# Performance work log

Hardware: AMD Instinct MI355X
Metric: run time of the kernel (lower is better)

Reference implementation:

```python
import math
import jax, jax.numpy as jnp
from jax import lax

D_MODEL = 1024
BATCH = 8
SEQ = 8192
DEPTH = 2

GRID_W = 64
CTX_LEN = 256
N_HEADS = 8
N_KV_HEADS = 2
HEAD_DIM = D_MODEL // N_HEADS
GQA_GROUP = N_HEADS // N_KV_HEADS
ROPE_THETA = 10000.0
Q_BLOCK = 128
Q_W = N_HEADS * HEAD_DIM
KV_W = N_KV_HEADS * HEAD_DIM
HY_WIDTH = D_MODEL
HY_SHORT = 3
HY_EMB = 33
HY_BANDS = (HY_EMB - 1) // 2
HY_FILTER_HIDDEN = 64
HY_TARGET = 1e-2
HY_FAST_PCT = 0.3
HY_SLOW_PCT = 1.5
HY_MAX_DECAY = math.log(HY_TARGET) / HY_FAST_PCT
HY_MIN_DECAY = math.log(HY_TARGET) / HY_SLOW_PCT
HY_SHIFT = 0.05
POOL_WIDTH = D_MODEL
POOL_WINDOWS = (2, 4, 8, 16)
POOL_GROUP = POOL_WIDTH // len(POOL_WINDOWS)
N_BRANCH = 3
D_FF = -(-8 * D_MODEL // (3 * 256)) * 256
DN_ALPHA = (2 * DEPTH) ** 0.25
DN_BETA = (8 * DEPTH) ** -0.25
EPS = 1e-6

C_Q = 0
C_K = C_Q + Q_W
C_V = C_K + KV_W
C_HY = C_V + KV_W
C_POOL = C_HY + 3 * HY_WIDTH
C_GATE = C_POOL + POOL_WIDTH
IN_WIDTH = C_GATE + N_BRANCH * D_MODEL


def layer_norm(x, g, b):
    xf = x.astype(jnp.float32)
    mu = jnp.mean(xf, axis=-1, keepdims=True)
    var = jnp.mean(jnp.square(xf - mu), axis=-1, keepdims=True)
    return ((xf - mu) * lax.rsqrt(var + EPS) * g + b).astype(x.dtype)


def rms_norm(x, g):
    xf = x.astype(jnp.float32)
    y = xf * lax.rsqrt(jnp.mean(jnp.square(xf), axis=-1, keepdims=True) + EPS)
    return (y * g).astype(x.dtype)


def axial_rope(x, rows, cols):
    half = HEAD_DIM // 2
    quarter = half // 2
    inv = jnp.power(ROPE_THETA, -jnp.arange(quarter, dtype=jnp.float32) / quarter)

    def rot(xh, pos):
        ang = pos.astype(jnp.float32)[:, None] * inv[None, :]
        cos = jnp.cos(ang)[None, :, None, :]
        sin = jnp.sin(ang)[None, :, None, :]
        a, b = xh[..., :quarter], xh[..., quarter:]
        return jnp.concatenate([a * cos - b * sin, b * cos + a * sin], axis=-1)

    xf = x.astype(jnp.float32)
    return jnp.concatenate([rot(xf[..., :half], rows), rot(xf[..., half:], cols)], axis=-1).astype(x.dtype)


def queries(p, q_norm_g):
    B, L = p.shape[0], p.shape[1]
    return rms_norm(p[..., C_Q:C_K].reshape(B, L, N_HEADS, HEAD_DIM), q_norm_g)


def kv_heads(pkv, k_norm_g):
    B, L = pkv.shape[0], pkv.shape[1]
    k = rms_norm(pkv[..., :KV_W].reshape(B, L, N_KV_HEADS, HEAD_DIM), k_norm_g)
    v = pkv[..., KV_W:].reshape(B, L, N_KV_HEADS, HEAD_DIM)
    return k, v


def block_attention(q, k, v):
    B, Lq = q.shape[0], q.shape[1]
    nb = Lq // Q_BLOCK
    qb = q.reshape(B, nb, Q_BLOCK, N_KV_HEADS, GQA_GROUP, HEAD_DIM).transpose(1, 0, 2, 3, 4, 5)
    kf = k.astype(jnp.float32)
    vf = v.astype(jnp.float32)
    scale = HEAD_DIM ** -0.5

    def one_block(qi):
        s = jnp.einsum('bqkgd,btkd->bkgqt', qi.astype(jnp.float32), kf) * scale
        pr = jax.nn.softmax(s, axis=-1)
        return jnp.einsum('bkgqt,btkd->bqkgd', pr, vf)

    o = lax.map(one_block, qb)
    return o.transpose(1, 0, 2, 3, 4, 5).reshape(B, Lq, Q_W).astype(q.dtype)


def hyena_kernel(L, w1, b1, freq, w2, b2, w3):
    f32 = jnp.float32
    t_idx = jnp.arange(L, dtype=f32)
    t01 = t_idx / max(L - 1, 1)
    bands = jnp.linspace(1e-4, HY_BANDS - 1, HY_BANDS, dtype=f32)
    ang = (2.0 * math.pi / L) * t_idx[:, None] * bands[None, :]
    feats = jnp.concatenate([t01[:, None], jnp.cos(ang), -jnp.sin(ang)], axis=-1)
    h = jnp.sin(freq * (feats @ w1 + b1))
    h = jnp.sin(freq * (h @ w2 + b2))
    h = (h @ w3).astype(f32)
    deltas = jnp.abs(jnp.linspace(HY_MIN_DECAY, HY_MAX_DECAY, HY_WIDTH, dtype=f32))
    window = jnp.exp(-t01[:, None] * deltas[None, :]) + HY_SHIFT
    h_fwd = h[:, :HY_WIDTH] * window
    h_bwd = h[:, HY_WIDTH:] * window
    kern = jnp.concatenate([h_fwd, jnp.zeros((1, HY_WIDTH), f32), h_bwd[:0:-1]], axis=0)
    return kern * lax.rsqrt(jnp.sum(jnp.square(kern), axis=0, keepdims=True) + EPS)


def hyena_mixer(u, lp):
    B, L, _ = u.shape
    pad = HY_SHORT // 2
    up = jnp.pad(u, ((0, 0), (pad, HY_SHORT - 1 - pad), (0, 0)))
    s = lp['hy_conv_b']
    for j in range(HY_SHORT):
        s = s + up[:, j:j + L] * lp['hy_conv_w'][j]
    v, x0, x1 = jnp.split(s, 3, axis=-1)
    z = (v * x1).astype(jnp.float32)
    kern = hyena_kernel(L, lp['hf_w1'], lp['hf_b1'], lp['hf_freq'], lp['hf_w2'], lp['hf_b2'], lp['hf_w3'])
    n = 2 * L
    zf = jnp.fft.rfft(z, n=n, axis=1)
    kf = jnp.fft.rfft(kern, n=n, axis=0)
    y = jnp.fft.irfft(zf * kf[None], n=n, axis=1)[:, :L]
    y = y + z * lp['hy_d'].astype(jnp.float32)
    return (y * x0.astype(jnp.float32)).astype(u.dtype)


def pool_mixer(u, pool_w, pool_scale):
    B, L, C = u.shape
    uf = u.astype(jnp.float32)
    cs = jnp.concatenate([jnp.zeros((B, 1, C), jnp.float32), jnp.cumsum(uf, axis=1)], axis=1)
    t = jnp.arange(L)
    outs = []
    for gi, w in enumerate(POOL_WINDOWS):
        before = w // 2
        after = w - 1 - before
        lo = jnp.clip(t - before, 0, L)
        hi = jnp.clip(t + after + 1, 0, L)
        csg = cs[..., gi * POOL_GROUP:(gi + 1) * POOL_GROUP]
        cnt = (hi - lo).astype(jnp.float32)[None, :, None]
        mean = (csg[:, hi] - csg[:, lo]) / cnt
        outs.append(mean - uf[..., gi * POOL_GROUP:(gi + 1) * POOL_GROUP])
    m = jnp.stack(outs, axis=2)
    y = jnp.einsum('blgc,gcd->blgd', m, pool_w.astype(jnp.float32)).reshape(B, L, C)
    return (y * pool_scale).astype(u.dtype)


def stream_mixer(p, q, k_all, v_all, lp):
    attn = block_attention(q, k_all, v_all)
    hy = hyena_mixer(p[..., C_HY:C_POOL], lp)
    pool = pool_mixer(p[..., C_POOL:C_GATE], lp['pool_w'], lp['pool_scale'])
    gates = jax.nn.sigmoid(p[..., C_GATE:].astype(jnp.float32)).astype(p.dtype)
    wb = lp['w_branch']
    merged = (gates[..., :D_MODEL] * (hy @ wb[0])
              + gates[..., D_MODEL:2 * D_MODEL] * (attn @ wb[1])
              + gates[..., 2 * D_MODEL:] * (pool @ wb[2]))
    return merged @ lp['w_out']


def swiglu(h, lp):
    return (jax.nn.silu(h @ lp['ffn_w1']) * (h @ lp['ffn_w3'])) @ lp['ffn_w2']


def trunk_layer(xl, xc, c, c_ctx, rows, cols, lp, last):
    mod_l = (jax.nn.silu(c) @ lp['w_ada'] + lp['b_ada'])[:, None, :]
    mod_c = jax.nn.silu(c_ctx) @ lp['w_ada'] + lp['b_ada']
    sh1_l, sc1_l, g1_l, sh2_l, sc2_l, g2_l = jnp.split(mod_l, 6, axis=-1)
    sh1_c, sc1_c, g1_c, sh2_c, sc2_c, g2_c = jnp.split(mod_c, 6, axis=-1)

    hl = xl * (1 + sc1_l) + sh1_l
    hc = xc * (1 + sc1_c) + sh1_c
    pl = hl @ lp['w_in']
    if last:
        kc, vc = kv_heads(hc @ lp['w_in'][:, C_K:C_HY], lp['k_norm_g'])
    else:
        pc = hc @ lp['w_in']
        kc, vc = kv_heads(pc[..., C_K:C_HY], lp['k_norm_g'])

    ql = axial_rope(queries(pl, lp['q_norm_g']), rows, cols)
    kl, vl = kv_heads(pl[..., C_K:C_HY], lp['k_norm_g'])
    kl = axial_rope(kl, rows, cols)
    k_all = jnp.concatenate([kc, kl], axis=1)
    v_all = jnp.concatenate([vc, vl], axis=1)
    xl = layer_norm(DN_ALPHA * xl + g1_l * stream_mixer(pl, ql, k_all, v_all, lp), lp['ln1_g'], lp['ln1_b'])
    xl = layer_norm(DN_ALPHA * xl + g2_l * swiglu(xl * (1 + sc2_l) + sh2_l, lp), lp['ln2_g'], lp['ln2_b'])

    if not last:
        qc = queries(pc, lp['q_norm_g'])
        xc = layer_norm(DN_ALPHA * xc + g1_c * stream_mixer(pc, qc, kc, vc, lp), lp['ln1_g'], lp['ln1_b'])
        xc = layer_norm(DN_ALPHA * xc + g2_c * swiglu(xc * (1 + sc2_c) + sh2_c, lp), lp['ln2_g'], lp['ln2_b'])
    return xl, xc


def setup_inputs(seed: int = 0) -> dict:
    key = jax.random.key(seed)
    ks = jax.random.split(key, 32)
    f32 = jnp.float32
    L = DEPTH
    D = D_MODEL

    def nrm(k, shape, s):
        return jax.random.normal(k, shape, f32) * s

    return {
        'x': nrm(ks[0], (BATCH, SEQ, D), 1.0),
        'c': nrm(ks[1], (BATCH, D), 1.0),
        'ctx': nrm(ks[2], (BATCH, CTX_LEN, D), 1.0),
        'c_ctx': nrm(ks[3], (D,), 1.0),
        'w_ada': nrm(ks[4], (L, D, 6 * D), 0.5 * D ** -0.5),
        'b_ada': nrm(ks[5], (L, 6 * D), 0.01),
        'w_in': nrm(ks[6], (L, D, IN_WIDTH), D ** -0.5),
        'q_norm_g': 1.0 + nrm(ks[7], (L, HEAD_DIM), 0.02),
        'k_norm_g': 1.0 + nrm(ks[8], (L, HEAD_DIM), 0.02),
        'hy_conv_w': nrm(ks[9], (L, HY_SHORT, 3 * HY_WIDTH), HY_SHORT ** -0.5),
        'hy_conv_b': nrm(ks[10], (L, 3 * HY_WIDTH), 0.02),
        'hf_w1': nrm(ks[11], (L, HY_EMB, HY_FILTER_HIDDEN), HY_EMB ** -0.5),
        'hf_b1': nrm(ks[12], (L, HY_FILTER_HIDDEN), 0.02),
        'hf_freq': 1.0 + nrm(ks[13], (L, HY_FILTER_HIDDEN), 0.02),
        'hf_w2': nrm(ks[14], (L, HY_FILTER_HIDDEN, HY_FILTER_HIDDEN), HY_FILTER_HIDDEN ** -0.5),
        'hf_b2': nrm(ks[15], (L, HY_FILTER_HIDDEN), 0.02),
        'hf_w3': nrm(ks[16], (L, HY_FILTER_HIDDEN, 2 * HY_WIDTH), HY_FILTER_HIDDEN ** -0.5),
        'hy_d': nrm(ks[17], (L, HY_WIDTH), 0.5),
        'pool_w': nrm(ks[18], (L, len(POOL_WINDOWS), POOL_GROUP, POOL_GROUP), POOL_GROUP ** -0.5),
        'pool_scale': 1.0 + nrm(ks[19], (L, POOL_WIDTH), 0.05),
        'w_branch': nrm(ks[20], (L, N_BRANCH, D, D), D ** -0.5),
        'w_out': nrm(ks[21], (L, D, D), D ** -0.5 * DN_BETA),
        'ln1_g': 1.0 + nrm(ks[22], (L, D), 0.02),
        'ln1_b': nrm(ks[23], (L, D), 0.02),
        'ln2_g': 1.0 + nrm(ks[24], (L, D), 0.02),
        'ln2_b': nrm(ks[25], (L, D), 0.02),
        'ffn_w1': nrm(ks[26], (L, D, D_FF), D ** -0.5),
        'ffn_w3': nrm(ks[27], (L, D, D_FF), D ** -0.5),
        'ffn_w2': nrm(ks[28], (L, D_FF, D), D_FF ** -0.5 * DN_BETA),
    }


def reference(x, c, ctx, c_ctx, w_ada, b_ada, w_in, q_norm_g, k_norm_g, hy_conv_w, hy_conv_b,
              hf_w1, hf_b1, hf_freq, hf_w2, hf_b2, hf_w3, hy_d, pool_w, pool_scale, w_branch, w_out,
              ln1_g, ln1_b, ln2_g, ln2_b, ffn_w1, ffn_w3, ffn_w2):
    n_tok = x.shape[1]
    ROWS = n_tok // GRID_W
    rows = jnp.repeat(jnp.arange(ROWS), GRID_W)
    cols = jnp.tile(jnp.arange(GRID_W), ROWS)
    xl, xc = x, ctx
    for l in range(DEPTH):
# ... rest of the reference not shown
```

## Files before the change

kernel.hip:

```cpp
#include <hip/hip_runtime.h>
#include <hip/hip_cooperative_groups.h>
#include <cstdio>
#include <cstdint>
namespace cg = cooperative_groups;
#ifndef PROBE_SYNC
#define PROBE_SYNC 0
#endif
#ifndef PROBE_FFT
#define PROBE_FFT 0
#endif
#ifndef PROBE_ATT
#define PROBE_ATT 0
#endif
#ifndef PROBE_GEMM
#define PROBE_GEMM 0
#endif
#ifndef PROBE_PREP
#define PROBE_PREP 0
#endif
#ifndef PROBE_EW
#define PROBE_EW 0
#endif
#define GSYNC() do { XcdBarrier xb_; xb_.bar = (unsigned*)(p.ws + OFF_BAR); xb_.x = xb_xcc_id(); xb_.st = (volatile LAS unsigned*)(LAS unsigned char*)(lds + LDS_BYTES - 16); xcd_barrier(xb_); if (PROBE_SYNC) xcd_barrier(xb_); } while (0)

// ... 401 lines not shown
        const float2 uu = cmulc(f2, w1), vv = cmulc(f3, w1), u2 = make_float2(-vv.y, vv.x);
        X[a0] = cadd(f0, uu); X[a2] = csub(f0, uu); X[a1] = cadd(f1, u2); X[a3] = csub(f1, u2);
    }
    __syncthreads();
}
DEVI void r4f(float2& e0, float2& e1, float2& e2, float2& e3, float2 w1, float2 w2) {
    const float2 f0 = cadd(e0, e2), f2 = cmul(csub(e0, e2), w1), f1 = cadd(e1, e3), d13 = csub(e1, e3);
    const float2 f3 = cmul(make_float2(d13.y, -d13.x), w1);
    e0 = cadd(f0, f1); e1 = cmul(csub(f0, f1), w2); e2 = cadd(f2, f3); e3 = cmul(csub(f2, f3), w2);
}
DEVI void r4i(float2& g0, float2& g1, float2& g2, float2& g3, float2 w1, float2 w2) {
    const float2 t = cmulc(g1, w2), f0 = cadd(g0, t), f1 = csub(g0, t), t2 = cmulc(g3, w2), f2 = cadd(g2, t2), f3 = csub(g2, t2);
    const float2 uu = cmulc(f2, w1), vv = cmulc(f3, w1), u2 = make_float2(-vv.y, vv.x);
    g0 = cadd(f0, uu); g2 = csub(f0, uu); g1 = cadd(f1, u2); g3 = csub(f1, u2);
}
template <int LQ> DEVI int r16_sb(int base) {
    if (LQ == 10) return sw(base);
    if (LQ == 6) return base ^ ((base >> 5) & 1);
    return base ^ ((((base >> 6) & 1) * 6) ^ (((base >> 7) & 3) << 3));
}
template <int LQ> DEVI int r16_addr(int sb, int e) {
    if (LQ == 10) return sb + e * 1024;
    if (LQ == 6) return (sb ^ (((e & 1) * 6) ^ (((e >> 1) & 3) << 3))) + 64 * e;
    return sb ^ ((4 * e) ^ (e >> 3));
}
template <int LQ, bool INV, int HALF = 0> DEVI void fft_r16_pass(float2* X, const float2* tab) {
    constexpr int q = 1 << LQ; const int tid = opq_v(threadIdx.x);
#pragma unroll 1
    for (int i = 0; i < 2; ++i) {
        const int g = tid + NTHR * i; const int j = g & (q - 1); const int base = ((g >> LQ) << (LQ + 4)) + j;
        float2 x[16]; const int sb = r16_sb<LQ>(base);
#pragma unroll
        for (int e = 0; e < 16; ++e) x[e] = (HALF == 1 && e >= 8) ? make_float2(0.f, 0.f) : X[r16_addr<LQ>(sb, e)];
        const float2 wb = twid(tab, j << (10 - LQ));
        float2 w[4]; w[0] = wb; w[1] = cmul(wb, make_float2(0.92387953251128674f, -0.38268343236508977f)); w[2] = cmul(wb, make_float2(0.70710678118654752f, -0.70710678118654752f));
        w[3] = cmul(wb, make_float2(0.38268343236508977f, -0.92387953251128674f));
        const float2 wb2 = cmul(wb, wb), w4 = cmul(wb2, wb2), w8 = cmul(w4, w4);
        if (!INV) {
#pragma unroll
            for (int e = 0; e < 4; ++e) r4f(x[e], x[e + 4], x[e + 8], x[e + 12], w[e], cmul(w[e], w[e]));
#pragma unroll
            for (int m = 0; m < 4; ++m) r4f(x[4 * m], x[4 * m + 1], x[4 * m + 2], x[4 * m + 3], w4, w8);
        } else {
#pragma unroll
            for (int m = 0; m < 4; ++m) r4i(x[4 * m], x[4 * m + 1], x[4 * m + 2], x[4 * m + 3], w4, w8);
#pragma unroll
            for (int e = 0; e < 4; ++e) r4i(x[e], x[e + 4], x[e + 8], x[e + 12], w[e], cmul(w[e], w[e]));
        }
#pragma unroll
        for (int e = 0; e < 16; ++e) if (!(HALF == 2 && e >= 8)) X[r16_addr<LQ>(sb, e)] = x[e];
    }
    __syncthreads();
}
DEVI void fft_mid_mul(float2* X, const float2* kfc) {
    const int tid = opq_v(threadIdx.x);
#pragma unroll 1
    for (int ib = 0; ib < 8; ib += 4) {
        f32x4 k01[4], k23[4];
#pragma unroll
        for (int u = 0; u < 4; ++u) { const int base = (tid + NTHR * (ib + u)) * 4; k01[u] = *(const f32x4*)(kfc + base); k23[u] = *(const f32x4*)(kfc + base + 2); }
#pragma unroll
        for (int u = 0; u < 4; ++u) {
            const int base = (tid + NTHR * (ib + u)) * 4;
            const int a0 = sw(base), a1 = sw(base + 1), a2 = sw(base + 2), a3 = sw(base + 3);
            const float2 e0 = X[a0], e1 = X[a1], e2 = X[a2], e3 = X[a3];
            const float2 f0 = cadd(e0, e2), f2 = csub(e0, e2), f1 = cadd(e1, e3), d13 = csub(e1, e3), f3 = make_float2(d13.y, -d13.x);
            const float2 g0 = cmul(cadd(f0, f1), make_float2(k01[u][0], k01[u][1])), g1 = cmul(csub(f0, f1), make_float2(k01[u][2], k01[u][3]));
            const float2 g2 = cmul(cadd(f2, f3), make_float2(k23[u][0], k23[u][1])), g3 = cmul(csub(f2, f3), make_float2(k23[u][2], k23[u][3]));
            const float2 h0 = cadd(g0, g1), h1 = csub(g0, g1), h2 = cadd(g2, g3), h3 = csub(g2, g3), u2 = make_float2(-h3.y, h3.x);
            X[a0] = cadd(h0, h2); X[a2] = csub(h0, h2); X[a1] = cadd(h1, u2); X[a3] = csub(h1, u2);
        }
    }
    __syncthreads();
}
DEVI void fft_fwd(float2* X, const float2* tab) { fft_r16_pass<10, false>(X, tab); fft_r16_pass<6, false>(X, tab); fft_r16_pass<2, false>(X, tab); fft_fwd_pass<0>(X, tab); }
DEVI void fft_inv(float2* X, const float2* tab) { fft_inv_pass<0>(X, tab); fft_r16_pass<2, true>(X, tab); fft_r16_pass<6, true>(X, tab); fft_r16_pass<10, true>(X, tab); }

DEVI float block_sum(float v, float* red) {
    v = wave_sum(v); const int tid = opq_v(threadIdx.x);
    __syncthreads();
    if ((tid & 63) == 0) red[tid >> 6] = v;
    __syncthreads();
    float s = 0.f;
#pragma unroll
    for (int i = 0; i < 8; ++i) s += red[i];
    return s;
}

template <int MAP> DEVI void wt_transpose(const float* src, int K, int N, bf16_t* dst, float* lds, int bid, int nb) {
    const int tid = opq_v(threadIdx.x), ntn = N / 256, ntiles = (K / 64) * ntn;
    for (int tile = bid; tile < ntiles; tile += nb) {
        const int k0 = (tile / ntn) * 64, n0 = (tile % ntn) * 256;
        __syncthreads();
        f32x4 v[8];
#pragma unroll
        for (int ps = 0; ps < 8; ++ps) v[ps] = *(const f32x4*)(src + (size_t)(k0 + (tid >> 6) + 8 * ps) * N + n0 + (tid & 63) * 4);
#pragma unroll
        for (int ps = 0; ps < 8; ++ps) { const int kk = (tid >> 6) + 8 * ps, nn = (tid & 63) * 4;
            lds[kk * 257 + nn] = v[ps][0]; lds[kk * 257 + nn + 1] = v[ps][1]; lds[kk * 257 + nn + 2] = v[ps][2]; lds[kk * 257 + nn + 3] = v[ps][3]; }
        __syncthreads();
#pragma unroll
        for (int ps = 0; ps < 4; ++ps) { const int nn = (tid >> 3) + 64 * ps, k8 = (tid & 7) * 8; float o[8];
#pragma unroll
            for (int i = 0; i < 8; ++i) o[i] = lds[(k8 + i) * 257 + nn];
            const int n = n0 + nn; const int nd = MAP == 0 ? n : (8 * (n >> 2) + (n & 3) + (MAP == 2 ? 4 : 0));
            *(u32x4*)(dst + (size_t)nd * K + k0 + k8) = pack8(o); }
    }
}
DEVI void wpc_job(const float* pool_w, const float* pool_s, const float* wb2, bf16_t* dst, float* lds, int bid, int nb) {
    const int tid = opq_v(threadIdx.x);
    float* sa = lds;
    float* sb = lds + 64 * 257;
    for (int tile = bid; tile < 256; tile += nb) {
        const int g = tile >> 6, c0 = ((tile >> 4) & 3) * 64, e0 = (tile & 15) * 64;
        __syncthreads();
        for (int idx = tid; idx < 64 * 256; idx += NTHR) { const int cc = idx >> 8, d = idx & 255; sa[cc * 257 + d] = pool_w[((size_t)g * 256 + c0 + cc) * 256 + d]; }
        for (int idx = tid; idx < 256 * 64; idx += NTHR) { const int d = idx >> 6, ee = idx & 63; sb[d * 65 + ee] = pool_s[g * 256 + d] * wb2[(size_t)(g * 256 + d) * DM + e0 + ee]; }
        __syncthreads();
        const int ee = tid >> 3, c8 = (tid & 7) * 8; float acc[8];
#pragma unroll
        for (int i = 0; i < 8; ++i) acc[i] = 0.f;
// ... 29 lines not shown
    float* h2 = h1 + 32 * 64;
    const float* w1 = p.in[I_HW1] + (size_t)l * 33 * 64; const float* b1 = p.in[I_HB1] + l * 64; const float* fq = p.in[I_HFREQ] + l * 64;
    const float* w2 = p.in[I_HW2] + (size_t)l * 64 * 64; const float* b2 = p.in[I_HB2] + l * 64; const float* w3 = p.in[I_HW3] + (size_t)l * 64 * 2048;
    const float inv_lm1 = 1.f / (float)(L - 1);
    for (int unit = bid; unit < L / 32; unit += nb) {
        const int t0 = unit * 32;
        __syncthreads();
        for (int idx = tid; idx < 32 * 33; idx += NTHR) { const int tt = idx / 33, f = idx % 33; const float tf = (float)(t0 + tt); float v;
            if (f == 0) v = tf * inv_lm1;
            else { const int bi = (f - 1) & 15; const float band = 1e-4f + (float)bi * ((15.f - 1e-4f) / 15.f); const float ang = (6.283185307179586f / (float)L) * tf * band; v = f <= 16 ? cosf(ang) : -sinf(ang); }
            feats[idx] = v; }
        __syncthreads();
#pragma unroll 1
        for (int k = 0; k < 4; ++k) { const int idx = tid + NTHR * k, tt = idx >> 6, j = idx & 63; float a = b1[j];
#pragma unroll 3
            for (int f = 0; f < 33; ++f) a += feats[tt * 33 + f] * w1[f * 64 + j];
            h1[idx] = sinf(fq[j] * a); }
        __syncthreads();
#pragma unroll 1
        for (int k = 0; k < 4; ++k) { const int idx = tid + NTHR * k, tt = idx >> 6, j = idx & 63; float a = b2[j];
#pragma unroll 8
            for (int i = 0; i < 64; ++i) a += h1[tt * 64 + i] * w2[i * 64 + j];
            h2[idx] = sinf(fq[j] * a); }
        __syncthreads();
        { const int wid = tid >> 6, lane = tid & 63, m = lane & 31, hi = lane >> 5;
          bf16x8 af[4];
#pragma unroll
          for (int kk = 0; kk < 4; ++kk) { float hv[8];
#pragma unroll
              for (int j = 0; j < 8; ++j) hv[j] = h2[m * 64 + 16 * kk + hi * 8 + j];
              const u32x4 pk = pack8(hv); af[kk] = *reinterpret_cast<const bf16x8*>(&pk); }
          const float dmin = -3.0701134573253946f, dmax = -15.350567286626973f;
#pragma unroll 1
          for (int tl = wid; tl < 64; tl += 8) {
              const int o = tl * 32 + m, isb = tl >> 5;
              f32x16 acc = {};
#pragma unroll
              for (int kk = 0; kk < 4; ++kk) { float wv[8];
#pragma unroll
                  for (int j = 0; j < 8; ++j) wv[j] = w3[(size_t)(16 * kk + hi * 8 + j) * 2048 + o];
                  const u32x4 pk = pack8(wv);
                  acc = __builtin_amdgcn_mfma_f32_32x32x16_bf16(*reinterpret_cast<const bf16x8*>(&pk), af[kk], acc, 0, 0, 0); }
              const int t = t0 + m; const float t01 = (float)t * inv_lm1;
#pragma unroll
              for (int r = 0; r < 16; ++r) { const int c = (tl * 32 + (r & 3) + 8 * (r >> 2) + 4 * hi) & 1023;
                  const float delta = fabsf(dmin + (float)c * ((dmax - dmin) / 1023.f)); const float val = acc[r] * (__expf(-t01 * delta) + 0.05f);
                  if (mode == 0) { if (!isb) dst[(size_t)c * FFTN + t] = val; else if (t > 0) dst[(size_t)c * FFTN + FFTN - t] = val; else dst[(size_t)c * FFTN + SEQ] = 0.f; }
                  else { if (!isb) dst[c * 512 + 256 + t] = val; else if (t > 0) dst[c * 512 + 256 - t] = val; else dst[c * 512] = 0.f; }
              }
          }
        }
    }
}
DEVI void kf_job(const float* kt, const float* hyd, float2* kf, char* ldsc, int bid, int nb) {
    const int tid = opq_v(threadIdx.x); float2* X = (float2*)ldsc; float2* tab = (float2*)(ldsc + FFTN * 8); float* red = (float*)(tab + 128);
    __syncthreads(); fft_tables(tab); __syncthreads();
    for (int u = bid; u < 512; u += nb) {
        const int c0 = 2 * u, c1 = c0 + 1;
        float ss0 = 0.f, ss1 = 0.f;
#pragma unroll 2
        for (int i = 0; i < 8; ++i) { const int t4 = (tid + NTHR * i) * 4; const f32x4 va = *(const f32x4*)(kt + (size_t)c0 * FFTN + t4), vb = *(const f32x4*)(kt + (size_t)c1 * FFTN + t4);
            ss0 += va[0] * va[0] + va[1] * va[1] + va[2] * va[2] + va[3] * va[3]; ss1 += vb[0] * vb[0] + vb[1] * vb[1] + vb[2] * vb[2] + vb[3] * vb[3];
            X[sw(t4)] = make_float2(va[0], vb[0]); X[sw(t4 + 1)] = make_float2(va[1], vb[1]); X[sw(t4 + 2)] = make_float2(va[2], vb[2]); X[sw(t4 + 3)] = make_float2(va[3], vb[3]); }
        const float tot0 = block_sum(ss0, red); const float tot1 = block_sum(ss1, red);
        const float sc0 = 0.5f * rsqrtf(tot0 + EPSF) * (1.f / FFTN), sc1 = 0.5f * rsqrtf(tot1 + EPSF) * (1.f / FFTN); const float dd0 = hyd[c0] * (1.f / FFTN), dd1 = hyd[c1] * (1.f / FFTN);
        fft_fwd(X, tab);
#pragma unroll 4
        for (int i = 0; i < 32; ++i) { const int pp = tid + NTHR * i; const int k = (int)(__brev((unsigned)pp) >> 18); const int pq = (int)(__brev((unsigned)((FFTN - k) & (FFTN - 1))) >> 18);
            const float2 xp = X[sw(pp)], xq = X[sw(pq)];
            kf[(size_t)c0 * FFTN + pp] = make_float2((xp.x + xq.x) * sc0 + dd0, (xp.y - xq.y) * sc0);
            kf[(size_t)c1 * FFTN + pp] = make_float2((xp.y + xq.y) * sc1 + dd1, (xq.x - xp.x) * sc1); }
        __syncthreads();
    }
}
DEVI void fftconv_job(const bf16_t* zt, bf16_t* zo, const float2* kf, char* ldsc, int bid, int nb) {
    const int tid = opq_v(threadIdx.x); float2* X = (float2*)ldsc; float2* tab = (float2*)(ldsc + FFTN * 8);
    __syncthreads(); fft_tables(tab); __syncthreads();
    for (int c = bid; c < 1024; c += nb) {
        const bf16_t* z0 = zt + (size_t)c * SEQ; const bf16_t* z1 = zt + (size_t)(1024 + c) * SEQ;
#pragma unroll
        for (int i = 0; i < 2; ++i) { const int t8 = (tid + NTHR * i) * 8; float a[8], b[8]; ld8bf(z0 + t8, a); ld8bf(z1 + t8, b);
#pragma unroll
            for (int e = 0; e < 8; ++e) X[sw(t8 + e)] = make_float2(a[e], b[e]); }
        __syncthreads();
        fft_r16_pass<10, false, 1>(X, tab); fft_r16_pass<6, false>(X, tab); fft_r16_pass<2, false>(X, tab);
        fft_mid_mul(X, kf + (size_t)c * FFTN);
        fft_r16_pass<2, true>(X, tab); fft_r16_pass<6, true>(X, tab); fft_r16_pass<10, true, 2>(X, tab);
#pragma unroll
        for (int i = 0; i < 2; ++i) { const int t8 = (tid + NTHR * i) * 8; float a[8], b[8];
#pragma unroll
            for (int e = 0; e < 8; ++e) { const float2 v = X[sw(t8 + e)]; a[e] = v.x; b[e] = v.y; }
            *(u32x4*)(zo + (size_t)c * SEQ + t8) = pack8(a); *(u32x4*)(zo + (size_t)(1024 + c) * SEQ + t8) = pack8(b); }
        __syncthreads();
    }
}
DEVI void ctxconv_job(bf16_t* zt, const float* kc, const float* hyd, float* lds, int bid, int nb) {
    const int tid = opq_v(threadIdx.x); float* zs = lds; float* ks = lds + 256; float* red = lds + 768;
    for (int unit = bid; unit < NBATCH * 1024; unit += nb) {
        const int c = unit & 1023; bf16_t* z = zt + (size_t)unit * 256;
        __syncthreads();
        const float kv = kc[c * 512 + tid]; ks[tid] = kv; if (tid < 256) zs[tid] = bf2f(z[tid]);
        const float tot = block_sum(kv * kv, red);
        const float nrm = rsqrtf(tot + EPSF);
        if (tid < 256) { float a = 0.f;
            for (int s = 0; s < 256; ++s) a += ks[256 + tid - s] * zs[s];
            z[tid] = (bf16_t)(cvt_pk_bf16(a * nrm + hyd[c] * zs[tid], 0.f) & 0xffffu); }
    }
    __syncthreads();
}

DEVI void headfix_one(const Params& p, const Chunk& ch, int l, u32x4 raw, int r, int hh, int li, bf16_t* P, bf16_t* kall, const float2* rope) {
    float x[8]; unpack8(raw, x);
    float ss = 0.f;
#pragma unroll
    for (int i = 0; i < 8; ++i) ss += x[i] * x[i];
    ss += __shfl_xor(ss, 1); ss += __shfl_xor(ss, 2); ss += __shfl_xor(ss, 4); ss += __shfl_xor(ss, 8);
    const float rstd = rsqrtf(ss * (1.f / 128.f) + EPSF);
    const float* gw = (hh < 8 ? p.in[I_QG] : p.in[I_KG]) + l * 128 + li * 8;
    float y[8];
#pragma unroll
    for (int i = 0; i < 8; ++i) y[i] = x[i] * rstd * gw[i];
    if (!ch.isctx) {
        const int t = r & (SEQ - 1); const int pos = (li < 8) ? (t >> 6) : (t & 63); const int f0 = 8 * (li & 3);
#pragma unroll
        for (int i = 0; i < 8; ++i) { const float yp = __shfl_xor(y[i], 4); const float2 cs = rope[pos * 32 + f0 + i];
            y[i] = (li & 4) ? (y[i] * cs.x + yp * cs.y) : (y[i] * cs.x - yp * cs.y); }
    }
    if (hh < 8) {
#pragma unroll
        for (int i = 0; i < 8; ++i) y[i] *= 0.12751743082459868f; }
    const u32x4 w = pack8(y);
    if (hh < 8) *(u32x4*)(P + (size_t)r * INW + hh * 128 + li * 8) = w;
    else { const size_t kvrow = (size_t)(ch.b0 + (r >> ch.lgL)) * KVLEN + ch.koff + (r & (ch.L - 1)); *(u32x4*)(kall + kvrow * 256 + (hh - 8) * 128 + li * 8) = w; }
}
DEVI void headfix_job(const Params& p, const Chunk& ch, int l, int full, int bid, int nb) {
    const int tid = opq_v(threadIdx.x), li = tid & 15, grp = tid >> 4;
    bf16_t* P = (bf16_t*)(p.ws + OFF_P); bf16_t* kall = (bf16_t*)(p.ws + OFF_KALL);
    const float2* rope = (const float2*)(p.ws + OFF_ROPE);
    const int nh = full ? 10 : 2, npairs = ch.nrows * nh;
    for (int pb = bid * 128; pb < npairs; pb += nb * 128) {
        int r[4], hh[4]; u32x4 raw[4];
#pragma unroll
        for (int k = 0; k < 4; ++k) { const int pi = pb + k * 32 + grp; r[k] = full ? pi / 10 : (pi >> 1); hh[k] = full ? pi - r[k] * 10 : 8 + (pi & 1);
            raw[k] = *(const u32x4*)(P + (size_t)r[k] * INW + hh[k] * 128 + li * 8); }
#pragma unroll
        for (int k = 0; k < 4; ++k) headfix_one(p, ch, l, raw[k], r[k], hh[k], li, P, kall, rope);
    }
}
DEVI void conv3x8(const bf16_t* P, int r, int t, int L, int colP, const float* cw, const float* cb, int colW, float* s) {
    float u0[8], u1[8], u2[8];
    ld8bf(P + (size_t)r * INW + colP, u1);
    if (t > 0) ld8bf(P + (size_t)(r - 1) * INW + colP, u0); else {
#pragma unroll
        for (int i = 0; i < 8; ++i) u0[i] = 0.f; }
    if (t < L - 1) ld8bf(P + (size_t)(r + 1) * INW + colP, u2); else {
#pragma unroll
        for (int i = 0; i < 8; ++i) u2[i] = 0.f; }
#pragma unroll
    for (int i = 0; i < 8; ++i) s[i] = cb[colW + i] + cw[colW + i] * u0[i] + cw[3072 + colW + i] * u1[i] + cw[6144 + colW + i] * u2[i];
}
DEVI void hypre_job(const Params& p, const Chunk& ch, int l, float* lds, int bid, int nb) {
    const int tid = opq_v(threadIdx.x); const bf16_t* P = (const bf16_t*)(p.ws + OFF_P); bf16_t* zt = (bf16_t*)(p.ws + OFF_ZT);
    const float* cw = p.in[I_HCW] + (size_t)l * 3 * 3072; const float* cb = p.in[I_HCB] + (size_t)l * 3072;
    const int ntiles = (ch.nrows / 64) * 8;
    for (int tile = bid; tile < ntiles; tile += nb) {
        const int r0 = (tile >> 3) * 64, c0 = (tile & 7) * 128, s = r0 >> ch.lgL, t0 = r0 & (ch.L - 1);
        __syncthreads();
#pragma unroll
        for (int k = 0; k < 2; ++k) { const int task = tid + NTHR * k, tt = task >> 4, cg8 = (task & 15) * 8, c = c0 + cg8;
            float sv[8], sx[8];
            conv3x8(P, r0 + tt, t0 + tt, ch.L, C_HY + c, cw, cb, c, sv);
            conv3x8(P, r0 + tt, t0 + tt, ch.L, C_HY + 2048 + c, cw, cb, 2048 + c, sx);
#pragma unroll
            for (int i = 0; i < 8; ++i) lds[(cg8 + i) * 65 + tt] = sv[i] * sx[i]; }
        __syncthreads();
#pragma unroll
        for (int k = 0; k < 2; ++k) { const int idx = tid + NTHR * k, row = idx >> 3, q8 = (idx & 7) * 8; float v[8];
#pragma unroll
            for (int e = 0; e < 8; ++e) v[e] = lds[row * 65 + q8 + e];
            *(u32x4*)(zt + ((size_t)(s * 1024 + c0 + row)) * ch.L + t0 + q8) = pack8(v); }
    }
}
DEVI void hypost_job(const Params& p, const Chunk& ch, int l, float* lds, int bid, int nb) {
    const int tid = opq_v(threadIdx.x); bf16_t* P = (bf16_t*)(p.ws + OFF_P); const bf16_t* zt = (const bf16_t*)(p.ws + OFF_ZT);
    const float* cw = p.in[I_HCW] + (size_t)l * 3 * 3072; const float* cb = p.in[I_HCB] + (size_t)l * 3072;
    const int ntiles = (ch.nrows / 64) * 8;
    for (int tile = bid; tile < ntiles; tile += nb) {
        const int r0 = (tile >> 3) * 64, c0 = (tile & 7) * 128, s = r0 >> ch.lgL, t0 = r0 & (ch.L - 1);
        __syncthreads();
#pragma unroll
        for (int k = 0; k < 2; ++k) { const int idx = tid + NTHR * k, row = idx >> 3, q8 = (idx & 7) * 8; float v[8];
            ld8bf(zt + ((size_t)(s * 1024 + c0 + row)) * ch.L + t0 + q8, v);
#pragma unroll
            for (int e = 0; e < 8; ++e) lds[row * 65 + q8 + e] = v[e]; }
        __syncthreads();
#pragma unroll
        for (int k = 0; k < 2; ++k) { const int task = tid + NTHR * k, tt = task >> 4, cg8 = (task & 15) * 8, c = c0 + cg8;
            float sx[8], o[8];
            conv3x8(P, r0 + tt, t0 + tt, ch.L, C_HY + 1024 + c, cw, cb, 1024 + c, sx);
// ... 105 lines not shown
            const unsigned tg = og / nx;
            if (og + 1u == (tg + 1u) * nx) xb_add(&bar[XB_TOPGEN], 1u);
            else XB_SPIN(xb_ld(&bar[XB_TOPGEN]) == tg, bar);
            __builtin_amdgcn_fence(__ATOMIC_ACQUIRE, "agent");
            xb_add(&bar[XB_XGEN(b.x)], 1u);
            asm volatile("s_waitcnt vmcnt(0)" ::: "memory");
        } else {
            XB_SPIN(xb_ld(&bar[XB_XGEN(b.x)]) == gen, bar);
            __builtin_amdgcn_fence(__ATOMIC_ACQUIRE, "agent");
            asm volatile("s_waitcnt vmcnt(0)" ::: "memory");
        }
    }
    __syncthreads();
}

__global__ void __launch_bounds__(NTHR, 2) fwd_megakernel(Params p) {
    extern __shared__ __attribute__((aligned(16))) unsigned char lds[];
    cg::grid_group grid = cg::this_grid();
    const int bid = opq_s(blockIdx.x), nb = opq_s(gridDim.x), tid = opq_v(threadIdx.x);
    unsigned char* ws = p.ws;
    float* ldsf = (float*)lds;
    bf16_t* P = (bf16_t*)(ws + OFF_P);
    float* MOD = (float*)(ws + OFF_MOD);
    volatile LAS unsigned* xst = (volatile LAS unsigned*)(LAS unsigned char*)(lds + LDS_BYTES - 16);
    if (tid < 4) xst[tid] = 0u;
    if (bid == 0) for (int i = tid; i < XCD_BAR_WORDS; i += NTHR) __hip_atomic_store((unsigned*)(ws + OFF_BAR) + i, 0u, __ATOMIC_RELAXED, __HIP_MEMORY_SCOPE_AGENT);
    __syncthreads();

    for (int rep = 0; rep < 1 + PROBE_PREP; ++rep) {
    for (int l = 0; l < 2; ++l) {
        wt_transpose<0>(p.in[I_WIN] + (size_t)l * DM * INW, DM, INW, (bf16_t*)(ws + OFF_WIN + l * SZ_WIN), ldsf, bid, nb);
        wt_transpose<0>(p.in[I_WBR] + (size_t)(l * 3 + 0) * DM * DM, DM, DM, (bf16_t*)(ws + OFF_WBR + l * SZ_WBR), ldsf, bid, nb);
        wt_transpose<0>(p.in[I_WBR] + (size_t)(l * 3 + 1) * DM * DM, DM, DM, (bf16_t*)(ws + OFF_WBR + l * SZ_WBR) + (size_t)DM * DM, ldsf, bid, nb);
        wt_transpose<0>(p.in[I_WOUT] + (size_t)l * DM * DM, DM, DM, (bf16_t*)(ws + OFF_WOUT + l * SZ_WOUT), ldsf, bid, nb);
        wt_transpose<1>(p.in[I_FW1] + (size_t)l * DM * DFF, DM, DFF, (bf16_t*)(ws + OFF_W13 + l * SZ_W13), ldsf, bid, nb);
        wt_transpose<2>(p.in[I_FW3] + (size_t)l * DM * DFF, DM, DFF, (bf16_t*)(ws + OFF_W13 + l * SZ_W13), ldsf, bid, nb);
        wt_transpose<0>(p.in[I_FW2] + (size_t)l * DFF * DM, DFF, DM, (bf16_t*)(ws + OFF_W2 + l * SZ_W2), ldsf, bid, nb);
        wpc_job(p.in[I_POOLW] + (size_t)l * 4 * 256 * 256, p.in[I_POOLS] + l * DM, p.in[I_WBR] + (size_t)(l * 3 + 2) * DM * DM,
                (bf16_t*)(ws + OFF_WBR + l * SZ_WBR) + (size_t)2 * DM * DM, ldsf, bid, nb);
    }
    modp_job(p, (float*)(ws + OFF_MODP), ldsf, bid, nb);
    for (int idx = bid * NTHR + tid; idx < 128 * 32; idx += nb * NTHR) { const int pos = idx >> 5, f = idx & 31; const float inv = powf(10000.f, -(float)f / 32.f); float s, c; sincosf((float)pos * inv, &s, &c);
        ((float2*)(ws + OFF_ROPE))[idx] = make_float2(c, s); }
    gen_filter(p, 0, SEQ, 0, (float*)(ws + OFF_P), ldsf, bid, nb);
    gen_filter(p, 1, SEQ, 0, (float*)(ws + OFF_P) + (size_t)1024 * FFTN, ldsf, bid, nb);
    gen_filter(p, 0, CTXL, 1, (float*)(ws + OFF_KC), ldsf, bid, nb);
    }
    grid.sync();
    (void)xcd_barrier_post((unsigned*)(ws + OFF_BAR), xst);
    for (int rep = 0; rep < 1 + PROBE_PREP; ++rep) {
    for (int idx = bid * NTHR + tid; idx < 2 * 9 * 6144; idx += nb * NTHR) { const int l = idx / (9 * 6144), rem = idx % (9 * 6144), j = rem % 6144; float a = p.in[I_BADA][l * 6144 + j];
        for (int ks = 0; ks < 16; ++ks) a += ((const float*)(ws + OFF_MODP))[((size_t)l * 16 + ks) * 9 * 6144 + rem];
        MOD[idx] = a; }
    kf_job((const float*)(ws + OFF_P), p.in[I_HYD], (float2*)(ws + OFF_KF), (char*)lds, bid, nb);
    kf_job((const float*)(ws + OFF_P) + (size_t)1024 * FFTN, p.in[I_HYD] + DM, (float2*)(ws + OFF_KF + SZ_KF), (char*)lds, bid, nb);
    }
    GSYNC();
    for (int rep = 0; rep < 1 + PROBE_PREP; ++rep) {
    for (size_t i4 = (size_t)bid * NTHR + tid; i4 < (size_t)NTOK * DM / 4; i4 += (size_t)nb * NTHR) {
        const size_t e = i4 * 4; const int r = (int)(e >> 10), c = (int)(e & 1023);
        const bool isc = r >= NLAT; const int mi = isc ? 8 : (r >> 13);
        const f32x4 xv = isc ? *(const f32x4*)(p.in[I_CTX] + (e - (size_t)NLAT * DM)) : *(const f32x4*)(p.in[I_X] + e);
        const f32x4 sh = *(const f32x4*)(MOD + (size_t)mi * 6144 + c), sc = *(const f32x4*)(MOD + (size_t)mi * 6144 + 1024 + c);
        const f32x4 h = xv * (sc + 1.f) + sh; u32x2 w; w.x = cvt_pk_bf16(h[0], h[1]); w.y = cvt_pk_bf16(h[2], h[3]);
        *(u32x2*)((bf16_t*)(ws + OFF_H) + e) = w;
    }
    }
    GSYNC();

    for (int l_ = 0; l_ < 2; ++l_) {
        const int l = opq_s(l_);
        const float* modl = MOD + (size_t)l * 9 * 6144;
        const bf16_t* Wint = (const bf16_t*)(ws + OFF_WIN + l * SZ_WIN);
        const bf16_t* Wbr = (const bf16_t*)(ws + OFF_WBR + l * SZ_WBR);
        for (int grp_ = 0; grp_ < 3; ++grp_) {
            const int grp = opq_s(grp_);
            const int ci_lo = grp == 0 ? -1 : 2 * (grp - 1), ci_hi = grp == 0 ? 0 : ci_lo + 2;
            const int gfull = !(grp == 0 && l == 1);
          for (int ci_ = ci_lo; ci_ < ci_hi; ++ci_) {
            const int ci = opq_s(ci_);
            const Chunk ch = mk_chunk(ci, p);
            const int full = gfull;
            { pg8::Gemm g; g.a0 = g.a1 = g.a2 = 0u; g.bseg = 0; g.A = (const bf16_t*)(ws + OFF_H) + (size_t)ch.row0g * DM; g.lda = DM; g.K = DM; g.M = ch.nrows;
              EpiA E; E.P = P; E.vall = (bf16_t*)(ws + OFF_VALL); E.lgL = ch.lgL; E.Lm1 = ch.L - 1; E.b0 = ch.b0; E.koff = ch.koff;
              if (full) { g.Bt = Wint; g.N = INW; E.col_off = 0; } else { g.Bt = Wint + (size_t)C_K * DM; g.N = 512; E.col_off = C_K; }
              pg8::StaticOrder S; S.init(g.M, g.N, nb, bid);
              for (int rep = 0; rep < 1 + PROBE_GEMM; ++rep) pg8::gemm_phase<EpiA>((LAS unsigned char*)lds, g, S, E); }
            GSYNC();
            for (int rep = 0; rep < 1 + PROBE_EW; ++rep) {
            headfix_job(p, ch, l, full, bid, nb);
            if (full) hypre_job(p, ch, l, ldsf, bid, nb); }
            GSYNC();
            if (!full) continue;
            { const int nqb = ch.L / 256, nun = (ch.nrows / ch.L) * NHEAD * nqb;
              float gq = 0.f, gk = 0.f;
              for (int i = 0; i < HD; ++i) { gq = fmaxf(gq, fabsf(p.in[I_QG][l * HD + i])); gk = fmaxf(gk, fabsf(p.in[I_KG][l * HD + i])); }
              const float mshift = 11.313708498984761f * gq * gk * 1.02f;
              for (int u = bid; u < nun; u += nb) {
                  int qb = u % nqb, h = (u / nqb) % NHEAD, s = u / (nqb * NHEAD);
                  if (!ch.isctx && nb == 256) {
                      const int xcd = bid & 7, slot = bid >> 3, rnd = u >> 8, g4 = xcd & 3, sub = (xcd >> 2) + 2 * rnd;
                      s = g4 >> 1; h = (g4 & 1) * 4 + sub; qb = slot; }
                  const int b = ch.b0 + s;
                  bf16_t* Qb = P + (size_t)(s * ch.L + qb * 256) * INW + h * HD;
                  const bf16_t* Kh = (const bf16_t*)(ws + OFF_KALL) + (size_t)b * KVLEN * 256 + (h >> 2) * HD;
                  const bf16_t* Vh = (const bf16_t*)(ws + OFF_VALL) + (size_t)b * KVLEN * 256 + (h >> 2) * HD;
                  att::attn_dense_body(Qb, Kh, Vh, Qb, ch.isctx ? CTXL : KVLEN, INW, 256, INW, mshift, (char*)lds);
              } }
            if (ch.isctx) ctxconv_job((bf16_t*)(ws + OFF_ZT), (const float*)(ws + OFF_KC), p.in[I_HYD] + l * DM, ldsf, bid, nb);
            else fftconv_job((const bf16_t*)(ws + OFF_ZT), (bf16_t*)(ws + OFF_ZT), (const float2*)(ws + OFF_KF + l * SZ_KF), (char*)lds, bid, nb);
            GSYNC();
            for (int rep = 0; rep < 1 + PROBE_EW; ++rep) { hypost_job(p, ch, l, ldsf, bid, nb); poolpre_job(p, ch, bid, nb); }
            GSYNC();
            { pg8::Gemm g; g.K = DM; g.M = ch.nrows; g.N = DM; g.A = P; g.lda = INW; g.Bt = Wbr; g.a0 = C_HY * 2; g.a1 = C_Q * 2; g.a2 = (C_HY + 2048) * 2; g.bseg = (size_t)DM * DM * 2;
              pg8::StaticOrder S; S.init(g.M, g.N, nb, bid, 3);
              EpiMerge E; E.P = P; E.mg = (bf16_t*)(ws + OFF_R2) + (size_t)(ci < 0 ? 0 : (ci & 1)) * CH_ROWS * DM;
              __syncthreads();
              for (int rep = 0; rep < 1 + PROBE_GEMM; ++rep) pg8::gemm_phase<EpiMerge>((LAS unsigned char*)lds, g, S, E); }
            GSYNC();
          }
            if (!gfull) continue;
            Chunk sc = mk_chunk(ci_lo, p);
            if (grp > 0) sc.nrows = 2 * CH_ROWS;
            bf16_t* H2 = (bf16_t*)(ws + OFF_H) + (size_t)sc.row0g * DM;
            { pg8::Gemm g; g.a0 = g.a1 = g.a2 = 0u; g.bseg = 0; g.A = (const bf16_t*)(ws + OFF_R2); g.lda = DM; g.K = DM; g.M = sc.nrows; g.N = DM; g.Bt = (const bf16_t*)(ws + OFF_WOUT + l * SZ_WOUT);
              pg8::StaticOrder S; S.init(g.M, g.N, nb, bid);
              EpiRes E; E.xl = l == 0 ? (sc.isctx ? p.in[I_CTX] : p.in[I_X] + (size_t)sc.row0g * DM) : sc.xl; E.gmod = modl + 2048; E.Y = sc.xl; E.lgL = sc.lgL; E.b0 = sc.b0; E.isctx = sc.isctx;
              __syncthreads();
              for (int rep = 0; rep < 1 + PROBE_GEMM; ++rep) pg8::gemm_phase<EpiRes>((LAS unsigned char*)lds, g, S, E); }
            GSYNC();
            for (int rep = 0; rep < 1 + PROBE_EW; ++rep) ln_job(sc, sc.xl, p.in[I_LN1G] + l * DM, p.in[I_LN1B] + l * DM, sc.xl, H2, modl, 3072, 4096, bid, nb);
            GSYNC();
            { pg8::Gemm g; g.a0 = g.a1 = g.a2 = 0u; g.bseg = 0; g.A = H2; g.lda = DM; g.K = DM; g.M = sc.nrows; g.N = 2 * DFF; g.Bt = (const bf16_t*)(ws + OFF_W13 + l * SZ_W13);
              pg8::StaticOrder S; S.init(g.M, g.N, nb, bid);
              EpiF1 E; E.G = P;
              for (int rep = 0; rep < 1 + PROBE_GEMM; ++rep) pg8::gemm_phase<EpiF1>((LAS unsigned char*)lds, g, S, E); }
            GSYNC();
            { pg8::Gemm g; g.a0 = g.a1 = g.a2 = 0u; g.bseg = 0; g.A = P; g.lda = DFF; g.K = DFF; g.M = sc.nrows; g.N = DM; g.Bt = (const bf16_t*)(ws + OFF_W2 + l * SZ_W2);
              pg8::StaticOrder S; S.init(g.M, g.N, nb, bid);
              EpiRes E; E.xl = sc.xl; E.gmod = modl + 5120; E.Y = sc.xl; E.lgL = sc.lgL; E.b0 = sc.b0; E.isctx = sc.isctx;
              for (int rep = 0; rep < 1 + PROBE_GEMM; ++rep) pg8::gemm_phase<EpiRes>((LAS unsigned char*)lds, g, S, E); }
            GSYNC();
            for (int rep = 0; rep < 1 + PROBE_EW; ++rep) ln_job(sc, sc.xl, p.in[I_LN2G] + l * DM, p.in[I_LN2B] + l * DM, sc.xl, l == 0 ? H2 : (bf16_t*)nullptr,
                   MOD + (size_t)9 * 6144, 0, 1024, bid, nb);
            if (!(l == 1 && grp == 2)) GSYNC();
        }
    }
}

extern "C" void kernel_launch(void* const* d_in, const int* in_sizes, int n_in, void* d_out, int out_size, void* d_ws, size_t ws_size, hipStream_t stream) {
    static int grid_blocks = 0;
    if (grid_blocks == 0) {
        if (n_in != 29 || out_size != NLAT * DM || ws_size < WS_END) { fprintf(stderr, "kernel_launch: unexpected shapes (n_in %d out %d ws %zu need %zu)\n", n_in, out_size, ws_size, (size_t)WS_END); grid_blocks = -1; return; }
        int dev = 0, cus = 0, per_cu = 0;
        hipGetDevice(&dev);
        hipDeviceGetAttribute(&cus, hipDeviceAttributeMultiprocessorCount, dev);
        if (hipFuncSetAttribute((const void*)fwd_megakernel, hipFuncAttributeMaxDynamicSharedMemorySize, LDS_BYTES) != hipSuccess) { fprintf(stderr, "kernel_launch: hipFuncSetAttribute failed\n"); grid_blocks = -1; return; }
        if (hipOccupancyMaxActiveBlocksPerMultiprocessor(&per_cu, (const void*)fwd_megakernel, NTHR, LDS_BYTES) != hipSuccess || per_cu < 1) { fprintf(stderr, "kernel_launch: occupancy query failed (%d)\n", per_cu); per_cu = 1; (void)hipGetLastError(); }
        grid_blocks = cus * 1;
        (void)per_cu;
    }
    if (grid_blocks < 0) return;
    Params p{};
// ... 7 lines not shown
```

Measured before the change: 14.40 ms.

## Store Hyena filter spectra as packed bf16 and simplify headfix loop

The precomputed FFT-domain Hyena filter coefficients are now stored as packed bf16 pairs (one 32-bit word per complex value) instead of float2. This halves the global traffic fftconv_job spends reading the filter spectrum for each channel and batch. Precision of the spectral multiply drops to bf16. Separately, headfix_job is restructured from batched 4-way loads into a simpler one-pair-per-group loop with unroll 2, which changes how memory latency is hidden there.

Result: no change. 14.31 ms (-0.6%).

```diff
diff --git a/kernel.hip b/kernel.hip
--- a/kernel.hip
+++ b/kernel.hip
@@ -477,21 +477,23 @@
     }
     __syncthreads();
 }
-DEVI void fft_mid_mul(float2* X, const float2* kfc) {
+DEVI void fft_mid_mul(float2* X, const unsigned* kfc) {
     const int tid = opq_v(threadIdx.x);
 #pragma unroll 1
     for (int ib = 0; ib < 8; ib += 4) {
-        f32x4 k01[4], k23[4];
-#pragma unroll
-        for (int u = 0; u < 4; ++u) { const int base = (tid + NTHR * (ib + u)) * 4; k01[u] = *(const f32x4*)(kfc + base); k23[u] = *(const f32x4*)(kfc + base + 2); }
+        u32x4 kq[4];
+#pragma unroll
+        for (int u = 0; u < 4; ++u) { const int base = (tid + NTHR * (ib + u)) * 4; kq[u] = *(const u32x4*)(kfc + base); }
 #pragma unroll
         for (int u = 0; u < 4; ++u) {
             const int base = (tid + NTHR * (ib + u)) * 4;
             const int a0 = sw(base), a1 = sw(base + 1), a2 = sw(base + 2), a3 = sw(base + 3);
             const float2 e0 = X[a0], e1 = X[a1], e2 = X[a2], e3 = X[a3];
             const float2 f0 = cadd(e0, e2), f2 = csub(e0, e2), f1 = cadd(e1, e3), d13 = csub(e1, e3), f3 = make_float2(d13.y, -d13.x);
-            const float2 g0 = cmul(cadd(f0, f1), make_float2(k01[u][0], k01[u][1])), g1 = cmul(csub(f0, f1), make_float2(k01[u][2], k01[u][3]));
-            const float2 g2 = cmul(cadd(f2, f3), make_float2(k23[u][0], k23[u][1])), g3 = cmul(csub(f2, f3), make_float2(k23[u][2], k23[u][3]));
+#define KFC(w) make_float2(__uint_as_float((w) << 16), __uint_as_float((w) & 0xffff0000u))
+            const float2 g0 = cmul(cadd(f0, f1), KFC(kq[u][0])), g1 = cmul(csub(f0, f1), KFC(kq[u][1]));
+            const float2 g2 = cmul(cadd(f2, f3), KFC(kq[u][2])), g3 = cmul(csub(f2, f3), KFC(kq[u][3]));
+#undef KFC
             const float2 h0 = cadd(g0, g1), h1 = csub(g0, g1), h2 = cadd(g2, g3), h3 = csub(g2, g3), u2 = make_float2(-h3.y, h3.x);
             X[a0] = cadd(h0, h2); X[a2] = csub(h0, h2); X[a1] = cadd(h1, u2); X[a3] = csub(h1, u2);
         }
@@ -627,7 +629,7 @@
         }
     }
 }
-DEVI void kf_job(const float* kt, const float* hyd, float2* kf, char* ldsc, int bid, int nb) {
+DEVI void kf_job(const float* kt, const float* hyd, unsigned* kf, char* ldsc, int bid, int nb) {
     const int tid = opq_v(threadIdx.x); float2* X = (float2*)ldsc; float2* tab = (float2*)(ldsc + FFTN * 8); float* red = (float*)(tab + 128);
     __syncthreads(); fft_tables(tab); __syncthreads();
     for (int u = bid; u < 512; u += nb) {
@@ -643,12 +645,12 @@
 #pragma unroll 4
         for (int i = 0; i < 32; ++i) { const int pp = tid + NTHR * i; const int k = (int)(__brev((unsigned)pp) >> 18); const int pq = (int)(__brev((unsigned)((FFTN - k) & (FFTN - 1))) >> 18);
             const float2 xp = X[sw(pp)], xq = X[sw(pq)];
-            kf[(size_t)c0 * FFTN + pp] = make_float2((xp.x + xq.x) * sc0 + dd0, (xp.y - xq.y) * sc0);
-            kf[(size_t)c1 * FFTN + pp] = make_float2((xp.y + xq.y) * sc1 + dd1, (xq.x - xp.x) * sc1); }
-        __syncthreads();
-    }
-}
-DEVI void fftconv_job(const bf16_t* zt, bf16_t* zo, const float2* kf, char* ldsc, int bid, int nb) {
+            kf[(size_t)c0 * FFTN + pp] = cvt_pk_bf16((xp.x + xq.x) * sc0 + dd0, (xp.y - xq.y) * sc0);
+            kf[(size_t)c1 * FFTN + pp] = cvt_pk_bf16((xp.y + xq.y) * sc1 + dd1, (xq.x - xp.x) * sc1); }
+        __syncthreads();
+    }
+}
+DEVI void fftconv_job(const bf16_t* zt, bf16_t* zo, const unsigned* kf, char* ldsc, int bid, int nb) {
     const int tid = opq_v(threadIdx.x); float2* X = (float2*)ldsc; float2* tab = (float2*)(ldsc + FFTN * 8);
     __syncthreads(); fft_tables(tab); __syncthreads();
     for (int c = bid; c < 1024; c += nb) {
@@ -684,42 +686,36 @@
     __syncthreads();
 }
 
-DEVI void headfix_one(const Params& p, const Chunk& ch, int l, u32x4 raw, int r, int hh, int li, bf16_t* P, bf16_t* kall, const float2* rope) {
-    float x[8]; unpack8(raw, x);
-    float ss = 0.f;
-#pragma unroll
-    for (int i = 0; i < 8; ++i) ss += x[i] * x[i];
-    ss += __shfl_xor(ss, 1); ss += __shfl_xor(ss, 2); ss += __shfl_xor(ss, 4); ss += __shfl_xor(ss, 8);
-    const float rstd = rsqrtf(ss * (1.f / 128.f) + EPSF);
-    const float* gw = (hh < 8 ? p.in[I_QG] : p.in[I_KG]) + l * 128 + li * 8;
-    float y[8];
-#pragma unroll
-    for (int i = 0; i < 8; ++i) y[i] = x[i] * rstd * gw[i];
-    if (!ch.isctx) {
-        const int t = r & (SEQ - 1); const int pos = (li < 8) ? (t >> 6) : (t & 63); const int f0 = 8 * (li & 3);
-#pragma unroll
-        for (int i = 0; i < 8; ++i) { const float yp = __shfl_xor(y[i], 4); const float2 cs = rope[pos * 32 + f0 + i];
-            y[i] = (li & 4) ? (y[i] * cs.x + yp * cs.y) : (y[i] * cs.x - yp * cs.y); }
-    }
-    if (hh < 8) {
-#pragma unroll
-        for (int i = 0; i < 8; ++i) y[i] *= 0.12751743082459868f; }
-    const u32x4 w = pack8(y);
-    if (hh < 8) *(u32x4*)(P + (size_t)r * INW + hh * 128 + li * 8) = w;
-    else { const size_t kvrow = (size_t)(ch.b0 + (r >> ch.lgL)) * KVLEN + ch.koff + (r & (ch.L - 1)); *(u32x4*)(kall + kvrow * 256 + (hh - 8) * 128 + li * 8) = w; }
-}
 DEVI void headfix_job(const Params& p, const Chunk& ch, int l, int full, int bid, int nb) {
     const int tid = opq_v(threadIdx.x), li = tid & 15, grp = tid >> 4;
     bf16_t* P = (bf16_t*)(p.ws + OFF_P); bf16_t* kall = (bf16_t*)(p.ws + OFF_KALL);
     const float2* rope = (const float2*)(p.ws + OFF_ROPE);
     const int nh = full ? 10 : 2, npairs = ch.nrows * nh;
-    for (int pb = bid * 128; pb < npairs; pb += nb * 128) {
-        int r[4], hh[4]; u32x4 raw[4];
-#pragma unroll
-        for (int k = 0; k < 4; ++k) { const int pi = pb + k * 32 + grp; r[k] = full ? pi / 10 : (pi >> 1); hh[k] = full ? pi - r[k] * 10 : 8 + (pi & 1);
-            raw[k] = *(const u32x4*)(P + (size_t)r[k] * INW + hh[k] * 128 + li * 8); }
-#pragma unroll
-        for (int k = 0; k < 4; ++k) headfix_one(p, ch, l, raw[k], r[k], hh[k], li, P, kall, rope);
+#pragma unroll 2
+    for (int pb = bid * 32; pb < npairs; pb += nb * 32) {
+        const int pi = pb + grp; const int r = pi / nh, hh = pi % nh + (full ? 0 : 8);
+        float x[8]; ld8bf(P + (size_t)r * INW + hh * 128 + li * 8, x);
+        float ss = 0.f;
+#pragma unroll
+        for (int i = 0; i < 8; ++i) ss += x[i] * x[i];
+        ss += __shfl_xor(ss, 1); ss += __shfl_xor(ss, 2); ss += __shfl_xor(ss, 4); ss += __shfl_xor(ss, 8);
+        const float rstd = rsqrtf(ss * (1.f / 128.f) + EPSF);
+        const float* gw = (hh < 8 ? p.in[I_QG] : p.in[I_KG]) + l * 128 + li * 8;
+        float y[8];
+#pragma unroll
+        for (int i = 0; i < 8; ++i) y[i] = x[i] * rstd * gw[i];
+        if (!ch.isctx) {
+            const int t = r & (SEQ - 1); const int pos = (li < 8) ? (t >> 6) : (t & 63); const int f0 = 8 * (li & 3);
+#pragma unroll
+            for (int i = 0; i < 8; ++i) { const float yp = __shfl_xor(y[i], 4); const float2 cs = rope[pos * 32 + f0 + i];
+                y[i] = (li & 4) ? (y[i] * cs.x + yp * cs.y) : (y[i] * cs.x - yp * cs.y); }
+        }
+        if (hh < 8) {
+#pragma unroll
+            for (int i = 0; i < 8; ++i) y[i] *= 0.12751743082459868f; }
+        const u32x4 w = pack8(y);
+        if (hh < 8) *(u32x4*)(P + (size_t)r * INW + hh * 128 + li * 8) = w;
+        else { const size_t kvrow = (size_t)(ch.b0 + (r >> ch.lgL)) * KVLEN + ch.koff + (r & (ch.L - 1)); *(u32x4*)(kall + kvrow * 256 + (hh - 8) * 128 + li * 8) = w; }
     }
 }
 DEVI void conv3x8(const bf16_t* P, int r, int t, int L, int colP, const float* cw, const float* cb, int colW, float* s) {
@@ -931,8 +927,8 @@
     for (int idx = bid * NTHR + tid; idx < 2 * 9 * 6144; idx += nb * NTHR) { const int l = idx / (9 * 6144), rem = idx % (9 * 6144), j = rem % 6144; float a = p.in[I_BADA][l * 6144 + j];
         for (int ks = 0; ks < 16; ++ks) a += ((const float*)(ws + OFF_MODP))[((size_t)l * 16 + ks) * 9 * 6144 + rem];
         MOD[idx] = a; }
-    kf_job((const float*)(ws + OFF_P), p.in[I_HYD], (float2*)(ws + OFF_KF), (char*)lds, bid, nb);
-    kf_job((const float*)(ws + OFF_P) + (size_t)1024 * FFTN, p.in[I_HYD] + DM, (float2*)(ws + OFF_KF + SZ_KF), (char*)lds, bid, nb);
+    kf_job((const float*)(ws + OFF_P), p.in[I_HYD], (unsigned*)(ws + OFF_KF), (char*)lds, bid, nb);
+    kf_job((const float*)(ws + OFF_P) + (size_t)1024 * FFTN, p.in[I_HYD] + DM, (unsigned*)(ws + OFF_KF + SZ_KF), (char*)lds, bid, nb);
     }
     GSYNC();
     for (int rep = 0; rep < 1 + PROBE_PREP; ++rep) {
@@ -987,7 +983,7 @@
                   att::attn_dense_body(Qb, Kh, Vh, Qb, ch.isctx ? CTXL : KVLEN, INW, 256, INW, mshift, (char*)lds);
               } }
             if (ch.isctx) ctxconv_job((bf16_t*)(ws + OFF_ZT), (const float*)(ws + OFF_KC), p.in[I_HYD] + l * DM, ldsf, bid, nb);
-            else fftconv_job((const bf16_t*)(ws + OFF_ZT), (bf16_t*)(ws + OFF_ZT), (const float2*)(ws + OFF_KF + l * SZ_KF), (char*)lds, bid, nb);
+            else fftconv_job((const bf16_t*)(ws + OFF_ZT), (bf16_t*)(ws + OFF_ZT), (const unsigned*)(ws + OFF_KF + l * SZ_KF), (char*)lds, bid, nb);
             GSYNC();
             for (int rep = 0; rep < 1 + PROBE_EW; ++rep) { hypost_job(p, ch, l, ldsf, bid, nb); poolpre_job(p, ch, bid, nb); }
             GSYNC();
```
